# Kernel optimization log

Measured on AMD Instinct MI355X. Metric: run time of the kernel, lower is better.

The kernel has to match this reference:

```python
import math
import jax
import jax.numpy as jnp
from jax import lax
import numpy as np

D_MODEL = 1024
BATCH = 4
SEQ = 8192
DEPTH = 2

GRID_W = 64
HEAD_DIM = 64
N_BRANCH = 4
BRANCH_W = 256
Q_BLOCK = 128
ROPE_THETA = 10000.0
EPS = 1e-6
NEG_INF = -1e30

MLA_HEADS = 4
MLA_Q_LORA = 256
MLA_KV_LORA = 128
MLA_NOPE = 64
MLA_ROPE = 32
MLA_V = 64

GQA_HEADS = 4
GQA_KV_HEADS = 2

DIL_PATTERNS = ((128, 1), (512, 4), (2048, 16))
DIL_GROUPS = 3
DIL_HEADS = 4

WIN_HEADS = 4
WIN_KV_HEADS = 2
WIN_HALF = 128
WIN_BLOCK = 128

T5_BUCKETS = 32
T5_MAX_DIST = 1024
T5_HEADS = DIL_GROUPS * DIL_HEADS + WIN_HEADS

IN_WIDTHS = (
    MLA_Q_LORA, MLA_KV_LORA, MLA_ROPE,
    GQA_HEADS * HEAD_DIM, GQA_KV_HEADS * HEAD_DIM, GQA_KV_HEADS * HEAD_DIM,
    DIL_GROUPS * DIL_HEADS * HEAD_DIM, DIL_GROUPS * DIL_HEADS * HEAD_DIM, DIL_GROUPS * DIL_HEADS * HEAD_DIM,
    WIN_HEADS * HEAD_DIM, WIN_KV_HEADS * HEAD_DIM, WIN_KV_HEADS * HEAD_DIM,
    N_BRANCH * BRANCH_W,
    N_BRANCH * D_MODEL,
)
IN_WIDTH = sum(IN_WIDTHS)


def rms_norm(x, g):
    xf = x.astype(jnp.float32)
    y = xf * lax.rsqrt(jnp.mean(xf * xf, axis=-1, keepdims=True) + EPS)
    return (y * g.astype(jnp.float32)).astype(x.dtype)


def rope_angles(pos, dim):
    inv = ROPE_THETA ** (-jnp.arange(0, dim, 2, dtype=jnp.float32) / dim)
    return pos.astype(jnp.float32)[:, None] * inv[None, :]


def apply_rope(x, ang):
    half = x.shape[-1] // 2
    xf = x.astype(jnp.float32)
    cos = jnp.cos(ang)[None, :, None, :]
    sin = jnp.sin(ang)[None, :, None, :]
    x1, x2 = xf[..., :half], xf[..., half:]
    return jnp.concatenate([x1 * cos - x2 * sin, x1 * sin + x2 * cos], axis=-1).astype(x.dtype)


def axial_rope(x, ang_row, ang_col):
    half = x.shape[-1] // 2
    return jnp.concatenate([apply_rope(x[..., :half], ang_row), apply_rope(x[..., half:], ang_col)], axis=-1)


def t5_bucket(rel):
    nb = T5_BUCKETS // 2
    max_exact = nb // 2
    n = jnp.abs(rel)
    nf = jnp.maximum(n, 1).astype(jnp.float32)
    large = max_exact + (jnp.log(nf / max_exact) / math.log(T5_MAX_DIST / max_exact)
                         * (nb - max_exact)).astype(jnp.int32)
    large = jnp.minimum(large, nb - 1)
    return jnp.where(rel > 0, nb, 0) + jnp.where(n < max_exact, n, large)


def band_t5_bias(table, block, stride, head_lo, hk, g):
    offs = jnp.arange(3 * block)[None, :] - block - jnp.arange(block)[:, None]
    bias = table[t5_bucket(offs * stride)][..., head_lo:head_lo + hk * g]
    return jnp.transpose(bias, (2, 0, 1)).reshape(hk, g, block, 3 * block).astype(jnp.float32)


def dense_attention(q, k, v):
    b, s, hk, g, d = q.shape
    scale = d ** -0.5
    nblk = s // Q_BLOCK
    qb = jnp.moveaxis(q.reshape(b, nblk, Q_BLOCK, hk, g, d), 1, 0)

    def attend(q_blk):
        logits = jnp.einsum("bqkgd,bskd->bkgqs", q_blk, k).astype(jnp.float32) * scale
        p = jax.nn.softmax(logits, axis=-1).astype(v.dtype)
        return jnp.einsum("bkgqs,bskd->bqkgd", p, v)

    out = lax.map(attend, qb)
    return jnp.moveaxis(out, 0, 1).reshape(b, s, hk, g, v.shape[-1])


def banded_attention(q, k, v, half_window, block, bias, sink):
    b, L, hk, g, d = q.shape
    dv = v.shape[-1]
    scale = d ** -0.5
    nblk = -(-L // block)
    lp = nblk * block
    pad = lp - L
    qp = jnp.pad(q, ((0, 0), (0, pad), (0, 0), (0, 0), (0, 0)))
    kp = jnp.pad(k, ((0, 0), (block, block + pad), (0, 0), (0, 0)))
    vp = jnp.pad(v, ((0, 0), (block, block + pad), (0, 0), (0, 0)))
    valid = jnp.pad(jnp.ones((L,), dtype=bool), (block, block + pad)).reshape(nblk + 2, block)
    kb = kp.reshape(b, nblk + 2, block, hk, d)
    vb = vp.reshape(b, nblk + 2, block, hk, dv)
    kband = jnp.concatenate([kb[:, :-2], kb[:, 1:-1], kb[:, 2:]], axis=2)
    vband = jnp.concatenate([vb[:, :-2], vb[:, 1:-1], vb[:, 2:]], axis=2)
    kvalid = jnp.concatenate([valid[:-2], valid[1:-1], valid[2:]], axis=1)
    offs = jnp.arange(3 * block)[None, :] - block - jnp.arange(block)[:, None]
    mask = (jnp.abs(offs) <= half_window)[None, :, :] & kvalid[:, None, :]
    qb = qp.reshape(b, nblk, block, hk, g, d)
    logits = jnp.einsum("bnqkgd,bnskd->bnkgqs", qb, kband).astype(jnp.float32) * scale + bias
    logits = jnp.where(mask[None, :, None, None], logits, NEG_INF)
    m = jnp.max(logits, axis=-1, keepdims=True)
    if sink is not None:
        sk = sink.astype(jnp.float32)[None, None, :, :, None, None]
        m = jnp.maximum(m, sk)
        e = jnp.exp(logits - m)
        ssum = jnp.sum(e, axis=-1, keepdims=True) + jnp.exp(sk - m)
    else:
        e = jnp.exp(logits - m)
        ssum = jnp.sum(e, axis=-1, keepdims=True)
    p = (e / ssum).astype(v.dtype)
    out = jnp.einsum("bnkgqs,bnskd->bnqkgd", p, vband).reshape(b, lp, hk, g, dv)[:, :L]
    lse = (m + jnp.log(ssum))[..., 0]
    lse = jnp.transpose(lse, (0, 1, 4, 2, 3)).reshape(b, lp, hk, g)[:, :L]
    return out, lse


def dilated_group(q, k, v, dilation, half_steps, bias):
    b, s, h, d = q.shape
    L = s // dilation

    def to_sub(t):
        return t.reshape(b, L, dilation, h, d).transpose(0, 2, 1, 3, 4).reshape(b * dilation, L, h, d)

    out, lse = banded_attention(to_sub(q)[:, :, :, None, :], to_sub(k), to_sub(v),
                                half_steps, half_steps, bias, None)
    out = out[:, :, :, 0].reshape(b, dilation, L, h, d).transpose(0, 2, 1, 3, 4).reshape(b, s, h, d)
    lse = lse[..., 0].reshape(b, dilation, L, h).transpose(0, 2, 1, 3).reshape(b, s, h)
    return out, lse


def setup_inputs(seed: int = 0) -> dict:
    key = jax.random.key(seed)
    ks = jax.random.split(key, 16)
    f32 = jnp.float32

    def nrm(k, shape, scale):
        return jax.random.normal(k, shape, f32) * scale

    def gain(k, shape):
        return 1.0 + 0.05 * jax.random.normal(k, shape, f32)

    return {
        "x": nrm(ks[0], (BATCH, SEQ, D_MODEL), 1.0),
        "norm_g": gain(ks[1], (DEPTH, D_MODEL)),
        "w_in": nrm(ks[2], (DEPTH, D_MODEL, IN_WIDTH), D_MODEL ** -0.5),
        "mla_q_norm_g": gain(ks[3], (DEPTH, MLA_Q_LORA)),
        "mla_kv_norm_g": gain(ks[4], (DEPTH, MLA_KV_LORA)),
        "w_mla_q_up": nrm(ks[5], (DEPTH, MLA_Q_LORA, MLA_HEADS * (MLA_NOPE + MLA_ROPE)), MLA_Q_LORA ** -0.5),
        "w_mla_kv_up": nrm(ks[6], (DEPTH, MLA_KV_LORA, MLA_HEADS * (MLA_NOPE + MLA_V)), MLA_KV_LORA ** -0.5),
        "gqa_q_norm_g": gain(ks[7], (DEPTH, HEAD_DIM)),
        "gqa_k_norm_g": gain(ks[8], (DEPTH, HEAD_DIM)),
        "win_sink": nrm(ks[9], (DEPTH, WIN_HEADS), 0.5),
        "t5_table": nrm(ks[10], (T5_BUCKETS, T5_HEADS), 0.2),
        "w_branch": nrm(ks[11], (DEPTH, N_BRANCH, BRANCH_W, D_MODEL), BRANCH_W ** -0.5),
        "w_out": nrm(ks[12], (DEPTH, D_MODEL, D_MODEL), D_MODEL ** -0.5),
        "final_norm_g": gain(ks[13], (D_MODEL,)),
    }


def reference(x, norm_g, w_in, mla_q_norm_g, mla_kv_norm_g, w_mla_q_up, w_mla_kv_up,
              gqa_q_norm_g, gqa_k_norm_g, win_sink, t5_table, w_branch, w_out, final_norm_g):
    b, s, _ = x.shape
    rows = s // GRID_W
    pos = jnp.arange(s, dtype=jnp.int32)
    row_idx = jnp.repeat(jnp.arange(rows, dtype=jnp.int32), GRID_W)
    col_idx = jnp.tile(jnp.arange(GRID_W, dtype=jnp.int32), rows)
    ang_1d = rope_angles(pos, MLA_ROPE)
    ang_row = rope_angles(row_idx, HEAD_DIM // 2)
    ang_col = rope_angles(col_idx, HEAD_DIM // 2)

    dil_bias = [band_t5_bias(t5_table, w // (2 * r), r, gi * DIL_HEADS, DIL_HEADS, 1)
                for gi, (w, r) in enumerate(DIL_PATTERNS)]
    g_win = WIN_HEADS // WIN_KV_HEADS
    win_bias = band_t5_bias(t5_table, WIN_BLOCK, 1, DIL_GROUPS * DIL_HEADS, WIN_KV_HEADS, g_win)
    split_at = np.cumsum(IN_WIDTHS)[:-1].tolist()
    g_gqa = GQA_HEADS // GQA_KV_HEADS

    for l in range(DEPTH):
        xn = rms_norm(x, norm_g[l])
        proj = xn @ w_in[l]
        (a_q, a_kv, a_kr, b_q, b_k, b_v, c_q, c_k, c_v,
         d_q, d_k, d_v, gate_path, merge_logits) = jnp.split(proj, split_at, axis=-1)

        cq = rms_norm(a_q, mla_q_norm_g[l])
        qa = (cq @ w_mla_q_up[l]).reshape(b, s, MLA_HEADS, MLA_NOPE + MLA_ROPE)
        q_a = jnp.concatenate([qa[..., :MLA_NOPE], apply_rope(qa[..., MLA_NOPE:], ang_1d)], axis=-1)
        ckv = rms_norm(a_kv, mla_kv_norm_g[l])
        kv = (ckv @ w_mla_kv_up[l]).reshape(b, s, MLA_HEADS, MLA_NOPE + MLA_V)
        k_rope = apply_rope(a_kr[:, :, None, :], ang_1d)
        k_a = jnp.concatenate([kv[..., :MLA_NOPE],
                               jnp.broadcast_to(k_rope, (b, s, MLA_HEADS, MLA_ROPE))], axis=-1)
        y_a = dense_attention(q_a[:, :, :, None, :], k_a, kv[..., MLA_NOPE:]).reshape(b, s, MLA_HEADS * MLA_V)

        q_b = axial_rope(rms_norm(b_q.reshape(b, s, GQA_HEADS, HEAD_DIM), gqa_q_norm_g[l]), ang_row, ang_col)
        k_b = axial_rope(rms_norm(b_k.reshape(b, s, GQA_KV_HEADS, HEAD_DIM), gqa_k_norm_g[l]), ang_row, ang_col)
        y_b = dense_attention(q_b.reshape(b, s, GQA_KV_HEADS, g_gqa, HEAD_DIM), k_b,
                              b_v.reshape(b, s, GQA_KV_HEADS, HEAD_DIM)).reshape(b, s, GQA_HEADS * HEAD_DIM)

        cq5 = c_q.reshape(b, s, DIL_GROUPS, DIL_HEADS, HEAD_DIM)
        ck5 = c_k.reshape(b, s, DIL_GROUPS, DIL_HEADS, HEAD_DIM)
        cv5 = c_v.reshape(b, s, DIL_GROUPS, DIL_HEADS, HEAD_DIM)
        outs, lses = [], []
        for gi, (w, r) in enumerate(DIL_PATTERNS):
            o, lse = dilated_group(cq5[:, :, gi], ck5[:, :, gi], cv5[:, :, gi], r, w // (2 * r), dil_bias[gi])
            outs.append(o)
            lses.append(lse)
        alpha = jax.nn.softmax(jnp.stack(lses, axis=0), axis=0)
        y_c = jnp.sum(alpha[..., None] * jnp.stack(outs, axis=0).astype(jnp.float32), axis=0)
        y_c = y_c.astype(x.dtype).reshape(b, s, DIL_HEADS * HEAD_DIM)

        y_d, _ = banded_attention(d_q.reshape(b, s, WIN_KV_HEADS, g_win, HEAD_DIM),
                                  d_k.reshape(b, s, WIN_KV_HEADS, HEAD_DIM),
                                  d_v.reshape(b, s, WIN_KV_HEADS, HEAD_DIM),
                                  WIN_HALF, WIN_BLOCK, win_bias,
                                  win_sink[l].reshape(WIN_KV_HEADS, g_win))
        y_d = y_d.reshape(b, s, WIN_HEADS * HEAD_DIM)

        y = jnp.concatenate([y_a, y_b, y_c, y_d], axis=-1) * jax.nn.silu(gate_path)
        branch = jnp.einsum("bsnc,ncd->bsnd", y.reshape(b, s, N_BRANCH, BRANCH_W), w_branch[l])
        gates = jax.nn.sigmoid(merge_logits.reshape(b, s, N_BRANCH, D_MODEL))
        x = x + jnp.sum(gates * branch, axis=2) @ w_out[l]

    return rms_norm(x, final_norm_g)
```

## Files before the change

### kernel.hip

```cpp
#include <hip/hip_runtime.h>
#include <hip/hip_cooperative_groups.h>
#include <cstdio>
namespace cg = cooperative_groups;

typedef unsigned short bf16_t;
using bf16x8 = __attribute__((ext_vector_type(8))) short;
using f32x4 = __attribute__((ext_vector_type(4))) float;
using u32x4 = __attribute__((ext_vector_type(4))) unsigned;
using f32x16 = __attribute__((ext_vector_type(16))) float;
using bf16x4 = __attribute__((ext_vector_type(4))) short;
#define DI __device__ __forceinline__

constexpr int SEQ = 8192;
constexpr int PW = 4864;
constexpr int C_BQ = 0, C_BK = 256, C_BV = 384, C_CQ = 512, C_CK = 1280, C_CV = 2048, C_DQ = 2816, C_DK = 3072,
              C_DV = 3200, C_GATE = 3328, C_AQ = 4352, C_AKV = 4608, C_AKR = 4736;
constexpr int C_MERGED = 512;

struct Params {
  const float* x; const float* norm_g; const float* w_in; const float* q_norm_g; const float* kv_norm_g;
  const float* w_q_up; const float* w_kv_up; const float* gq_g; const float* gk_g; const float* sink;
  const float* t5; const float* w_branch; const float* w_out; const float* final_g;
  float* out; char* ws;
};
// ... 234 lines not shown
  bf16_t* sA = (bf16_t*)smem; bf16_t* sB = sA + 2 * GST;
  const int mt = tile & 255, nt = tile >> 8;
  f32x4 acc[4][4]; zero_acc<4>(acc);
  gemm_mainloop<4>(acc, P_XN + (size_t)mt * 128 * 1024, 1024, P_W1T + ((size_t)l * 4864 + nt * 128) * 1024, 1024, 1024, sA, sB);
  const int lane = otid() & 63, wid = otid() >> 6, wm = wid >> 1, wn = wid & 1, fr = lane & 15, fq = lane >> 4;
#pragma unroll
  for (int mi = 0; mi < 4; ++mi)
#pragma unroll
    for (int ni = 0; ni < 4; ++ni) {
      size_t row = (size_t)mt * 128 + wm * 64 + mi * 16 + fr; int col = nt * 128 + wn * 64 + ni * 16 + fq * 4;
      uint2 o; o.x = pack2(acc[mi][ni][0], acc[mi][ni][1]); o.y = pack2(acc[mi][ni][2], acc[mi][ni][3]);
      *(uint2*)(P_PROJ + row * PW + col) = o;
    }
}

DI void row_scales(const bf16_t* A, int lda, int K, float* sRow) {
  const int row = otid() >> 1, half = otid() & 1;
  const int per = K >> 1;
  const bf16_t* a = A + (size_t)row * lda + half * per;
  float ss = 0.f;
  for (int c = 0; c < per; c += 8) {
    uint4 u = *(const uint4*)(a + c);
    float f;
    f = BLO(u.x); ss += f * f; f = BHI(u.x); ss += f * f; f = BLO(u.y); ss += f * f; f = BHI(u.y); ss += f * f;
    f = BLO(u.z); ss += f * f; f = BHI(u.z); ss += f * f; f = BLO(u.w); ss += f * f; f = BHI(u.w); ss += f * f;
  }
  ss += __shfl_xor(ss, 1);
  if (half == 0) sRow[row] = rsqrtf(ss / (float)K + 1e-6f);
}
DI void mla_item(const Params& p, int l, int item, char* smem) {
  bf16_t* sA = (bf16_t*)smem; bf16_t* sB = sA + 2 * GST; float* sRow = (float*)(sB + 2 * GST);
  const int lane = otid() & 63, wid = otid() >> 6, wm = wid >> 1, wn = wid & 1, fr = lane & 15, fq = lane >> 4;
  if (item < 768) {
    const int mt = item & 255, nt = item >> 8;
    const bf16_t* A = P_PROJ + (size_t)mt * 128 * PW + C_AQ;
    __syncthreads();
    row_scales(A, PW, 256, sRow);
    f32x4 acc[4][4]; zero_acc<4>(acc);
    gemm_mainloop<4>(acc, A, PW, P_WQT + ((size_t)l * 384 + nt * 128) * 256, 256, 256, sA, sB);
    if (nt < 2) {
#pragma unroll
      for (int mi = 0; mi < 4; ++mi)
#pragma unroll
        for (int ni = 0; ni < 4; ++ni) {
          int rl = wm * 64 + mi * 16 + fr; size_t t = (size_t)mt * 128 + rl; float s = sRow[rl] * QS96;
          int c = nt * 128 + wn * 64 + ni * 16 + fq * 4; int h = c >> 6, d = c & 63;
          uint2 o; o.x = pack2(acc[mi][ni][0] * s, acc[mi][ni][1] * s); o.y = pack2(acc[mi][ni][2] * s, acc[mi][ni][3] * s);
          *(uint2*)(P_QA + t * 384 + h * 96 + d) = o;
        }
    } else {
#pragma unroll
      for (int mi = 0; mi < 4; ++mi)
#pragma unroll
        for (int np = 0; np < 2; ++np) {
          int rl = wm * 64 + mi * 16 + fr; size_t t = (size_t)mt * 128 + rl; float s = sRow[rl] * QS96;
          int pos = (int)(t & (SEQ - 1)); int h = wn * 2 + np;
          const float* cs = P_ROPE + pos * 32 + fq * 4;
          float o1[4], o2[4];
#pragma unroll
          for (int j = 0; j < 4; ++j) {
            float x1 = acc[mi][np * 2][j] * s, x2 = acc[mi][np * 2 + 1][j] * s; float c = cs[j], sn = cs[16 + j];
            o1[j] = x1 * c - x2 * sn; o2[j] = x1 * sn + x2 * c;
          }
          uint2 a; a.x = pack2(o1[0], o1[1]); a.y = pack2(o1[2], o1[3]);
          uint2 b; b.x = pack2(o2[0], o2[1]); b.y = pack2(o2[2], o2[3]);
          *(uint2*)(P_QA + t * 384 + h * 96 + 64 + fq * 4) = a;
          *(uint2*)(P_QA + t * 384 + h * 96 + 80 + fq * 4) = b;
        }
    }
  } else if (item < 768 + 1024) {
    const int it = item - 768; const int mt = it & 255, h = it >> 8;
    const bf16_t* A = P_PROJ + (size_t)mt * 128 * PW + C_AKV;
    __syncthreads();
    row_scales(A, PW, 128, sRow);
    f32x4 acc[4][4]; zero_acc<4>(acc);
    gemm_mainloop<4>(acc, A, PW, P_WKVT + ((size_t)l * 512 + h * 128) * 128, 128, 128, sA, sB);
#pragma unroll
    for (int mi = 0; mi < 4; ++mi)
#pragma unroll
      for (int ni = 0; ni < 4; ++ni) {
        int rl = wm * 64 + mi * 16 + fr; size_t t = (size_t)mt * 128 + rl; float s = sRow[rl];
        int d = ni * 16 + fq * 4;
        uint2 o; o.x = pack2(acc[mi][ni][0] * s, acc[mi][ni][1] * s); o.y = pack2(acc[mi][ni][2] * s, acc[mi][ni][3] * s);
        if (wn == 0) *(uint2*)(P_KA + t * 384 + h * 96 + d) = o;
        else *(uint2*)(P_VA + t * 256 + h * 64 + d) = o;
      }
  } else {
    const int it = item - 1792;
    const int half = lane >> 5, pl = lane & 31;
    for (int i = 0; i < 32; ++i) {
      size_t t = (size_t)it * 128 + wid * 32 + i; int pos = (int)(t & (SEQ - 1));
      bf16_t* row = P_PROJ + t * PW;
#pragma unroll
      for (int s3 = 0; s3 < 3; ++s3) {
        int slot = s3 * 2 + half;
        bf16_t* hp = row + (slot < 4 ? C_BQ + slot * 64 : C_BK + (slot - 4) * 64);
        const float* g = (slot < 4 ? p.gq_g : p.gk_g) + l * 64;
        int d1, fi, ap;
        if (pl < 16) { d1 = pl; fi = pl; ap = pos >> 6; } else { d1 = 32 + (pl - 16); fi = pl - 16; ap = pos & 63; }
        float x1 = bf2f(hp[d1]), x2 = bf2f(hp[d1 + 16]);
        float ss = x1 * x1 + x2 * x2;
#pragma unroll
        for (int o = 16; o; o >>= 1) ss += __shfl_xor(ss, o);
        float sc = rsqrtf(ss * (1.0f / 64.0f) + 1e-6f);
        if (slot < 4) sc *= QS64;
        x1 = x1 * sc * g[d1]; x2 = x2 * sc * g[d1 + 16];
        float c = P_ROPE[ap * 32 + fi], sn = P_ROPE[ap * 32 + 16 + fi];
        hp[d1] = f2bf(x1 * c - x2 * sn); hp[d1 + 16] = f2bf(x1 * sn + x2 * c);
      }
      if (lane < 16) {
        float x1 = bf2f(row[C_AKR + lane]), x2 = bf2f(row[C_AKR + 16 + lane]);
        float c = P_ROPE[pos * 32 + lane], sn = P_ROPE[pos * 32 + 16 + lane];
        bf16_t o1 = f2bf(x1 * c - x2 * sn), o2 = f2bf(x1 * sn + x2 * c);
#pragma unroll
        for (int h = 0; h < 4; ++h) { P_KA[t * 384 + h * 96 + 64 + lane] = o1; P_KA[t * 384 + h * 96 + 80 + lane] = o2; }
      }
    }
  }
}

#define MFMA32(a, b, c) __builtin_amdgcn_mfma_f32_32x32x16_bf16((a), (b), (c), 0, 0, 0)
template <int OFF> DI bf16x4 tr_read(unsigned addr) {
  bf16x4 r; asm volatile("ds_read_b64_tr_b16 %0, %1 offset:%2" : "=&v"(r) : "v"(addr), "i"(OFF) : "memory"); return r;
}
DI float half_swap_max(float v) {
  auto rr = __builtin_amdgcn_permlane32_swap(__float_as_uint(v), __float_as_uint(v), false, false);
  return fmaxf(__uint_as_float(rr[0]), __uint_as_float(rr[1]));
}
DI float half_swap_sum(float v) {
  auto rr = __builtin_amdgcn_permlane32_swap(__float_as_uint(v), __float_as_uint(v), false, false);
  return __uint_as_float(rr[0]) + __uint_as_float(rr[1]);
}
DI bf16x8 pack8(const f32x16& p, int base) {
  u32x4 w = {pack2(p[base + 0], p[base + 1]), pack2(p[base + 2], p[base + 3]), pack2(p[base + 4], p[base + 5]), pack2(p[base + 6], p[base + 7])};
  return __builtin_bit_cast(bf16x8, w);
}
template <int DB, int VLD> DI void pv_block(f32x16& o, unsigned vb, bf16x8 pb0, bf16x8 pb1, bf16x8 pb2, bf16x8 pb3) {
  constexpr int RB = VLD * 2;
  bf16x4 l0 = tr_read<0 * RB + 64 * DB>(vb), h0 = tr_read<8 * RB + 64 * DB>(vb);
  bf16x4 l1 = tr_read<16 * RB + 64 * DB>(vb), h1 = tr_read<24 * RB + 64 * DB>(vb);
  bf16x4 l2 = tr_read<32 * RB + 64 * DB>(vb), h2 = tr_read<40 * RB + 64 * DB>(vb);
  bf16x4 l3 = tr_read<48 * RB + 64 * DB>(vb), h3 = tr_read<56 * RB + 64 * DB>(vb);
  asm volatile("s_waitcnt lgkmcnt(0)" ::: "memory"); __builtin_amdgcn_sched_barrier(0);
  o = MFMA32(__builtin_shufflevector(l0, h0, 0, 1, 2, 3, 4, 5, 6, 7), pb0, o);
  o = MFMA32(__builtin_shufflevector(l1, h1, 0, 1, 2, 3, 4, 5, 6, 7), pb1, o);
  o = MFMA32(__builtin_shufflevector(l2, h2, 0, 1, 2, 3, 4, 5, 6, 7), pb2, o);
  o = MFMA32(__builtin_shufflevector(l3, h3, 0, 1, 2, 3, 4, 5, 6, 7), pb3, o);
}
DI f32x16 splat16(float v) { f32x16 r;
#pragma unroll
  for (int i = 0; i < 16; ++i) r[i] = v;
  return r; }

template <int DQK>
DI void attn_dense_mfma(const bf16_t* Qb, int ldq, const bf16_t* Kb, int ldk, const bf16_t* Vb, int ldv, bf16_t* gate_io, char* smem, bool store) {
  constexpr int NS = DQK / 16, KLD = DQK + 8, VLD = 96, CPR = DQK / 8, NKC = (64 * CPR) / 256;
  constexpr int KBYTES = 64 * KLD * 2, VBYTES = 64 * VLD * 2;
  char* sKc = smem; char* sVc = smem + 2 * KBYTES;
  const int tid = otid(), lane = tid & 63, wid = tid >> 6, r = lane & 31, h = lane >> 5;
  bf16x8 qf[NS];
#pragma unroll
  for (int s = 0; s < NS; ++s) qf[s] = *(const bf16x8*)(Qb + (size_t)(wid * 32 + r) * ldq + 16 * s + 8 * h);
  const bf16_t* kp = Kb + (size_t)(tid >> 2) * ldk + (tid & 3) * (NKC * 8);
  const int kso = ((tid >> 2) * KLD + (tid & 3) * (NKC * 8)) * 2;
  const bf16_t* vp0 = Vb + (size_t)(tid >> 3) * ldv + (tid & 7) * 8;
  const bf16_t* vp1 = vp0 + (size_t)32 * ldv;
  const int vso = ((tid >> 3) * VLD + (tid & 7) * 8) * 2;
  const size_t kstep = (size_t)64 * ldk, vstep = (size_t)64 * ldv;
  u32x4 rk[NKC], rv[2];
#define KLOAD() do { _Pragma("unroll") for (int i = 0; i < NKC; ++i) rk[i] = *(const u32x4*)(kp + i * 8); kp += kstep; } while (0)
#define VLOAD() do { rv[0] = *(const u32x4*)vp0; rv[1] = *(const u32x4*)vp1; vp0 += vstep; vp1 += vstep; } while (0)
#define KSTORE(st) do { _Pragma("unroll") for (int i = 0; i < NKC; ++i) *(u32x4*)(sKc + (st) * KBYTES + kso + i * 16) = rk[i]; } while (0)
#define VSTORE(st) do { *(u32x4*)(sVc + (st) * VBYTES + vso) = rv[0]; *(u32x4*)(sVc + (st) * VBYTES + vso + 32 * VLD * 2) = rv[1]; } while (0)
#define QKT(P0, P1, st) do { \
    const bf16_t* sK = (const bf16_t*)(sKc + (st) * KBYTES) + r * KLD + 8 * h; \
    P0 = negm; P1 = negm; \
    _Pragma("unroll") for (int s = 0; s < NS; ++s) { \
      bf16x8 k0 = *(const bf16x8*)(sK + 16 * s); bf16x8 k1 = *(const bf16x8*)(sK + 32 * KLD + 16 * s); \
      P0 = MFMA32(k0, qf[s], P0); P1 = MFMA32(k1, qf[s], P1); } } while (0)
  const unsigned vb0 = (unsigned)(size_t)sVc + (unsigned)(((4 * h + ((lane & 15) >> 2)) * VLD + 16 * ((lane >> 4) & 1) + 4 * (lane & 3)) * 2);
  f32x16 o0 = splat16(0.f), o1 = splat16(0.f), negm = splat16(0.f);
  f32x16 pa0, pa1, pc0, pc1;
  float m_run = 0.f, l_run = 0.f;
  constexpr int NT = SEQ / 64;
  __syncthreads();
  KLOAD(); VLOAD(); KSTORE(0); VSTORE(0);
  KLOAD(); KSTORE(1);
  __syncthreads();
  QKT(pa0, pa1, 0);
  __syncthreads();
#define STEP(SC0, SC1, SN0, SN1, PAR, FIRST, LK, LV) do { \
    if (LK) KLOAD(); \
    if (LV) VLOAD(); \
    float pm = fmaxf(SC0[0], SC1[0]); \
    _Pragma("unroll") for (int i = 1; i < 16; i += 1) pm = fmaxf(fmaxf(pm, SC0[i]), SC1[i]); \
    pm = half_swap_max(pm); \
    if ((FIRST) || __any(pm > 8.0f)) { \
      float delta; \
      if (FIRST) delta = pm; \
      else { delta = fmaxf(pm, 0.f); float alpha = __builtin_amdgcn_exp2f(-delta); l_run *= alpha; \
        _Pragma("unroll") for (int i = 0; i < 16; ++i) { o0[i] *= alpha; o1[i] *= alpha; } } \
      m_run += delta; \
      _Pragma("unroll") for (int i = 0; i < 16; ++i) { SC0[i] -= delta; SC1[i] -= delta; } \
      negm = splat16(-m_run); \
    } \
    if (LV) QKT(SN0, SN1, (PAR) ^ 1); \
    float ls = 0.f; \
    _Pragma("unroll") for (int i = 0; i < 16; ++i) { SC0[i] = __builtin_amdgcn_exp2f(SC0[i]); SC1[i] = __builtin_amdgcn_exp2f(SC1[i]); ls += SC0[i] + SC1[i]; } \
    l_run += ls; \
    bf16x8 pb0 = pack8(SC0, 0), pb1 = pack8(SC0, 8), pb2 = pack8(SC1, 0), pb3 = pack8(SC1, 8); \
    const unsigned vb = vb0 + (PAR) * VBYTES; \
    pv_block<0, VLD>(o0, vb, pb0, pb1, pb2, pb3); \
    pv_block<1, VLD>(o1, vb, pb0, pb1, pb2, pb3); \
    if (LK) KSTORE(PAR); \
    if (LV) VSTORE((PAR) ^ 1); \
    __syncthreads(); } while (0)
  pc0 = negm; pc1 = negm;
  STEP(pa0, pa1, pc0, pc1, 0, true, 1, 1);
  STEP(pc0, pc1, pa0, pa1, 1, false, 1, 1);
  for (int j = 2; j < NT - 2; j += 2) {
    STEP(pa0, pa1, pc0, pc1, 0, false, 1, 1);
    STEP(pc0, pc1, pa0, pa1, 1, false, 1, 1);
  }
  STEP(pa0, pa1, pc0, pc1, 0, false, 0, 1);
  STEP(pc0, pc1, pa0, pa1, 1, false, 0, 0);
#undef STEP
#undef QKT
#undef KLOAD
#undef VLOAD
#undef KSTORE
#undef VSTORE
  if (!store) return;
  const float inv = 1.0f / half_swap_sum(l_run);
  bf16_t* grow = gate_io + (size_t)(wid * 32 + r) * PW;
#pragma unroll
  for (int db = 0; db < 2; ++db)
#pragma unroll
    for (int g4 = 0; g4 < 4; ++g4) {
      bf16_t* gp = grow + 32 * db + 8 * g4 + 4 * h;
      uint2 u = *(const uint2*)gp;
      float g[4] = {BLO(u.x), BHI(u.x), BLO(u.y), BHI(u.y)};
      float y[4];
#pragma unroll
      for (int e = 0; e < 4; ++e) { float ov = db == 0 ? o0[4 * g4 + e] : o1[4 * g4 + e]; y[e] = ov * inv * g[e] / (1.0f + __expf(-g[e])); }
      uint2 w; w.x = pack2(y[0], y[1]); w.y = pack2(y[2], y[3]);
      *(uint2*)gp = w;
    }
}
DI void dense_item(const Params& p, int combo, int qblk, char* smem, bool store) {
  const int br = combo >> 4, bh = combo & 15, b = bh >> 2, h = bh & 3;
  const size_t t0 = (size_t)b * SEQ + qblk * 128;
  bf16_t* gate_io = P_PROJ + t0 * PW + C_GATE + br * 256 + h * 64;
  if (br == 0)
    attn_dense_mfma<96>(P_QA + t0 * 384 + h * 96, 384, P_KA + (size_t)b * SEQ * 384 + h * 96, 384, P_VA + (size_t)b * SEQ * 256 + h * 64, 256, gate_io, smem, store);
  else
    attn_dense_mfma<64>(P_PROJ + t0 * PW + C_BQ + h * 64, PW, P_PROJ + (size_t)b * SEQ * PW + C_BK + (h >> 1) * 64, PW,
                        P_PROJ + (size_t)b * SEQ * PW + C_BV + (h >> 1) * 64, PW, gate_io, smem, store);
}

template <int W, bool SINK>
DI void attn_band_mfma(const bf16_t* Qb, size_t ldq, const bf16_t* Kb, const bf16_t* Vb, size_t ldk, int L, int i0,
                       const float* lut_g, float sink2, bf16_t* outp, size_t ldo, float* lse_out, size_t ldl, char* smem) {
  constexpr int NS = 4, KLD = 72, VLD = 96, NTW = (128 + 2 * W) / 64, LUTN = 2 * W + 1;
  constexpr int KBYTES = 64 * KLD * 2, VBYTES = 64 * VLD * 2;
  char* sKc = smem; char* sVc = smem + 2 * KBYTES; float* sLut = (float*)(smem + 2 * KBYTES + 2 * VBYTES);
  const int tid = otid(), lane = tid & 63, wid = tid >> 6, r = lane & 31, h = lane >> 5;
  __syncthreads();
  for (int e = tid; e < LUTN; e += 256) sLut[e] = lut_g[e];
  const int qi = i0 + wid * 32 + r;
  bf16x8 qf[NS];
#pragma unroll
  for (int s = 0; s < NS; ++s) qf[s] = *(const bf16x8*)(Qb + (size_t)qi * ldq + 16 * s + 8 * h);
  const int srow = tid >> 3, scc = tid & 7;
  u32x4 rk[2], rv[2];
#define BLOAD(k0) do { \
    rk[0] = *(const u32x4*)(Kb + (size_t)((k0) + srow) * ldk + scc * 8); rk[1] = *(const u32x4*)(Kb + (size_t)((k0) + srow + 32) * ldk + scc * 8); \
    rv[0] = *(const u32x4*)(Vb + (size_t)((k0) + srow) * ldk + scc * 8); rv[1] = *(const u32x4*)(Vb + (size_t)((k0) + srow + 32) * ldk + scc * 8); } while (0)
#define BSTORE(st) do { \
    *(u32x4*)(sKc + (st) * KBYTES + (srow * KLD + scc * 8) * 2) = rk[0]; *(u32x4*)(sKc + (st) * KBYTES + ((srow + 32) * KLD + scc * 8) * 2) = rk[1]; \
    *(u32x4*)(sVc + (st) * VBYTES + (srow * VLD + scc * 8) * 2) = rv[0]; *(u32x4*)(sVc + (st) * VBYTES + ((srow + 32) * VLD + scc * 8) * 2) = rv[1]; } while (0)
  const unsigned vb0 = (unsigned)(size_t)sVc + (unsigned)(((4 * h + ((lane & 15) >> 2)) * VLD + 16 * ((lane >> 4) & 1) + 4 * (lane & 3)) * 2);
  f32x16 o0 = splat16(0.f), o1 = splat16(0.f);
  float m_run = SINK ? sink2 : 0.f, l_run = (SINK && h == 0) ? 1.f : 0.f;
  bool seen = SINK;
  f32x16 negm = splat16(-m_run);
  const int lo = (i0 == 0) ? W / 64 : 0, hi = (i0 + 128 >= L) ? NTW - W / 64 : NTW;
  BLOAD(i0 - W + 64 * lo); BSTORE(0);
  __syncthreads();
  for (int j = lo; j < hi; ++j) {
    const int cur = (j - lo) & 1, k0 = i0 - W + 64 * j;
    if (j + 1 < hi) BLOAD(k0 + 64);
    const bf16_t* sK = (const bf16_t*)(sKc + cur * KBYTES);
    f32x16 p0 = negm, p1 = negm;
#pragma unroll
    for (int s = 0; s < NS; ++s) {
      bf16x8 k0f = *(const bf16x8*)(sK + r * KLD + 16 * s + 8 * h);
      bf16x8 k1f = *(const bf16x8*)(sK + (32 + r) * KLD + 16 * s + 8 * h);
      p0 = MFMA32(k0f, qf[s], p0);
      p1 = MFMA32(k1f, qf[s], p1);
    }
    const int offb = k0 + 4 * h - qi + W;
    float pm = -1e30f;
#pragma unroll
    for (int i = 0; i < 16; ++i) {
      int idx0 = offb + (i & 3) + 8 * (i >> 2), idx1 = idx0 + 32;
      int c0 = min(max(idx0, 0), 2 * W), c1 = min(max(idx1, 0), 2 * W);
      float b0 = sLut[c0], b1 = sLut[c1];
      p0[i] = ((unsigned)idx0 <= (unsigned)(2 * W)) ? p0[i] + b0 : -1e30f;
      p1[i] = ((unsigned)idx1 <= (unsigned)(2 * W)) ? p1[i] + b1 : -1e30f;
      pm = fmaxf(pm, fmaxf(p0[i], p1[i]));
    }
    pm = half_swap_max(pm);
    const bool has = pm > -1e29f;
    float delta = 0.f;
    if (has) { if (!seen) delta = pm; else if (pm > 8.0f) delta = pm; }
    if (__any(delta != 0.f)) {
      float alpha = seen ? __builtin_amdgcn_exp2f(-delta) : 1.0f;
      l_run *= alpha; m_run += delta;
#pragma unroll
      for (int i = 0; i < 16; ++i) { o0[i] *= alpha; o1[i] *= alpha; p0[i] -= delta; p1[i] -= delta; }
      negm = splat16(-m_run);
    }
    seen = seen || has;
    float ls = 0.f;
#pragma unroll
    for (int i = 0; i < 16; ++i) { p0[i] = __builtin_amdgcn_exp2f(p0[i]); p1[i] = __builtin_amdgcn_exp2f(p1[i]); ls += p0[i] + p1[i]; }
    l_run += ls;
    bf16x8 pb0 = pack8(p0, 0), pb1 = pack8(p0, 8), pb2 = pack8(p1, 0), pb3 = pack8(p1, 8);
    const unsigned vb = vb0 + cur * VBYTES;
    pv_block<0, VLD>(o0, vb, pb0, pb1, pb2, pb3);
    pv_block<1, VLD>(o1, vb, pb0, pb1, pb2, pb3);
    if (j + 1 < hi) BSTORE(cur ^ 1);
    __syncthreads();
  }
#undef BLOAD
#undef BSTORE
  const float ltot = half_swap_sum(l_run);
  const float inv = 1.0f / ltot;
  bf16_t* orow = outp + (size_t)qi * ldo;
  if (!SINK && h == 0) lse_out[(size_t)qi * ldl] = m_run + __log2f(ltot);
#pragma unroll
  for (int db = 0; db < 2; ++db)
#pragma unroll
    for (int g4 = 0; g4 < 4; ++g4) {
      bf16_t* gp = orow + 32 * db + 8 * g4 + 4 * h;
      float y[4];
      if (SINK) {
        uint2 u = *(const uint2*)gp;
        float g[4] = {BLO(u.x), BHI(u.x), BLO(u.y), BHI(u.y)};
#pragma unroll
        for (int e = 0; e < 4; ++e) { float ov = db == 0 ? o0[4 * g4 + e] : o1[4 * g4 + e]; y[e] = ov * inv * g[e] / (1.0f + __expf(-g[e])); }
      } else {
#pragma unroll
        for (int e = 0; e < 4; ++e) { float ov = db == 0 ? o0[4 * g4 + e] : o1[4 * g4 + e]; y[e] = ov * inv; }
      }
      uint2 w; w.x = pack2(y[0], y[1]); w.y = pack2(y[2], y[3]);
      *(uint2*)gp = w;
    }
}
DI void band_item(const Params& p, int l, int idx, char* smem) {
  if (idx < 3072) {
    const int g = idx >> 10, rem = idx & 1023, h = rem & 3, rem2 = rem >> 2, b = rem2 >> 6, u = rem2 & 63;
    const int sh = 2 * g, rr = 1 << sh;
    const int rho = u & (rr - 1), qblk = u >> sh;
    const size_t tok0 = (size_t)b * SEQ + rho;
    bf16_t* base = P_PROJ + tok0 * PW + g * 256 + h * 64;
    attn_band_mfma<64, false>(base + C_CQ, (size_t)rr * PW, base + C_CK, base + C_CV, (size_t)rr * PW, SEQ >> sh, qblk * 128,
                              P_LUTC + (g * 4 + h) * 129, 0.f, base + C_CQ, (size_t)rr * PW, P_LSE + tok0 * 12 + g * 4 + h, (size_t)rr * 12, smem);
  } else {
    const int it = idx - 3072, hq = it & 3, rem = it >> 2, b = rem >> 6, qblk = rem & 63;
    bf16_t* base = P_PROJ + (size_t)b * SEQ * PW;
    attn_band_mfma<128, true>(base + C_DQ + hq * 64, PW, base + C_DK + (hq >> 1) * 64, base + C_DV + (hq >> 1) * 64, PW, SEQ, qblk * 128,
                              P_LUTD + hq * 257, p.sink[l * 4 + hq] * LOG2E, base + C_GATE + 768 + hq * 64, PW, nullptr, 0, smem);
  }
}
DI void combine_c(const Params& p) {
  for (size_t u = (size_t)blockIdx.x * 256 + otid(); u < (size_t)32768 * 32; u += (size_t)gridDim.x * 256) {
    const size_t t = u >> 5; const int h = (int)(u >> 3) & 3, ch = (int)u & 7;
    const float* ls = P_LSE + t * 12 + h;
    float l0 = ls[0], l1 = ls[4], l2 = ls[8];
    float mx = fmaxf(l0, fmaxf(l1, l2));
    float a0 = __builtin_amdgcn_exp2f(l0 - mx), a1 = __builtin_amdgcn_exp2f(l1 - mx), a2 = __builtin_amdgcn_exp2f(l2 - mx);
    float inv = 1.0f / (a0 + a1 + a2); a0 *= inv; a1 *= inv; a2 *= inv;
    const bf16_t* row = P_PROJ + t * PW;
    uint4 x0 = *(const uint4*)(row + C_CQ + h * 64 + ch * 8), x1 = *(const uint4*)(row + C_CQ + 256 + h * 64 + ch * 8),
          x2 = *(const uint4*)(row + C_CQ + 512 + h * 64 + ch * 8);
    bf16_t* gp = P_PROJ + t * PW + C_GATE + 512 + h * 64 + ch * 8;
    uint4 gu = *(const uint4*)gp;
    unsigned xa[4] = {x0.x, x0.y, x0.z, x0.w}, xb[4] = {x1.x, x1.y, x1.z, x1.w}, xc[4] = {x2.x, x2.y, x2.z, x2.w}, gg[4] = {gu.x, gu.y, gu.z, gu.w};
    unsigned ov[4];
#pragma unroll
    for (int e = 0; e < 4; ++e) {
      float ylo = a0 * BLO(xa[e]) + a1 * BLO(xb[e]) + a2 * BLO(xc[e]);
      float yhi = a0 * BHI(xa[e]) + a1 * BHI(xb[e]) + a2 * BHI(xc[e]);
      float glo = BLO(gg[e]), ghi = BHI(gg[e]);
      ov[e] = pack2(ylo * glo / (1.0f + __expf(-glo)), yhi * ghi / (1.0f + __expf(-ghi)));
    }
    uint4 w; w.x = ov[0]; w.y = ov[1]; w.z = ov[2]; w.w = ov[3];
    *(uint4*)gp = w;
  }
}

DI void merge_tile(const Params& p, int l, int tile, char* smem) {
  bf16_t* sA = (bf16_t*)smem; bf16_t* sB = sA + 2 * GST;
  const int mt = tile & 255, nt = tile >> 8;
  f32x4 accM[4][4]; zero_acc<4>(accM);
#pragma unroll 1
  for (int n = 0; n < 4; ++n) {
    unsigned sg[4][4][2];
    {
      f32x4 accG[4][4]; zero_acc<4>(accG);
      gemm_mainloop<4>(accG, P_XN + (size_t)mt * 128 * 1024, 1024, P_WMT + ((size_t)l * 4096 + n * 1024 + nt * 128) * 1024, 1024, 1024, sA, sB);
#pragma unroll
      for (int mi = 0; mi < 4; ++mi)
#pragma unroll
        for (int ni = 0; ni < 4; ++ni) {
          float s0 = 1.0f / (1.0f + __expf(-accG[mi][ni][0])), s1 = 1.0f / (1.0f + __expf(-accG[mi][ni][1]));
          float s2 = 1.0f / (1.0f + __expf(-accG[mi][ni][2])), s3 = 1.0f / (1.0f + __expf(-accG[mi][ni][3]));
          sg[mi][ni][0] = pack2(s0, s1); sg[mi][ni][1] = pack2(s2, s3);
        }
    }
#pragma unroll
    for (int half = 0; half < 2; ++half) {
      f32x4 accB[4][2]; zero_acc<2>(accB);
      gemm_mainloop<2>(accB, P_PROJ + (size_t)mt * 128 * PW + C_GATE + n * 256, PW,
                       P_WBT + ((size_t)(l * 4 + n) * 1024 + nt * 128 + half * 32) * 256, 256, 256, sA, sB, 64);
#pragma unroll
      for (int mi = 0; mi < 4; ++mi)
#pragma unroll
        for (int ni = 0; ni < 2; ++ni) {
          const int nn = half * 2 + ni;
          accM[mi][nn][0] += accB[mi][ni][0] * BLO(sg[mi][nn][0]); accM[mi][nn][1] += accB[mi][ni][1] * BHI(sg[mi][nn][0]);
          accM[mi][nn][2] += accB[mi][ni][2] * BLO(sg[mi][nn][1]); accM[mi][nn][3] += accB[mi][ni][3] * BHI(sg[mi][nn][1]);
        }
    }
  }
  const int lane = otid() & 63, wid = otid() >> 6, wm = wid >> 1, wn = wid & 1, fr = lane & 15, fq = lane >> 4;
#pragma unroll
  for (int mi = 0; mi < 4; ++mi)
#pragma unroll
    for (int ni = 0; ni < 4; ++ni) {
      size_t row = (size_t)mt * 128 + wm * 64 + mi * 16 + fr; int col = nt * 128 + wn * 64 + ni * 16 + fq * 4;
      uint2 o; o.x = pack2(accM[mi][ni][0], accM[mi][ni][1]); o.y = pack2(accM[mi][ni][2], accM[mi][ni][3]);
      *(uint2*)(P_PROJ + row * PW + C_MERGED + col) = o;
    }
}

DI void outproj_tile(const Params& p, int l, int tile, char* smem) {
  bf16_t* sA = (bf16_t*)smem; bf16_t* sB = sA + 2 * GST;
  const int mt = tile & 255, nt = tile >> 8;
  f32x4 acc[4][4]; zero_acc<4>(acc);
  gemm_mainloop<4>(acc, P_PROJ + (size_t)mt * 128 * PW + C_MERGED, PW, P_WOT + ((size_t)l * 1024 + nt * 128) * 1024, 1024, 1024, sA, sB);
  const float* xin = l == 0 ? p.x : p.out;
  const int lane = otid() & 63, wid = otid() >> 6, wm = wid >> 1, wn = wid & 1, fr = lane & 15, fq = lane >> 4;
#pragma unroll
  for (int mi = 0; mi < 4; ++mi)
#pragma unroll
    for (int ni = 0; ni < 4; ++ni) {
      size_t row = (size_t)mt * 128 + wm * 64 + mi * 16 + fr; int col = nt * 128 + wn * 64 + ni * 16 + fq * 4;
      float4 xi = *(const float4*)(xin + row * 1024 + col);
      float4 o; o.x = xi.x + acc[mi][ni][0]; o.y = xi.y + acc[mi][ni][1]; o.z = xi.z + acc[mi][ni][2]; o.w = xi.w + acc[mi][ni][3];
      *(float4*)(p.out + row * 1024 + col) = o;
    }
}


#define XB_TMO      128
#define XB_XCNT(j)  (256  + 64 * (j))
#define XB_XSUB(j)  (1280 + 64 * (j))
#define XB_XGEN(j)  (2304 + 64 * (j))
#define XB_TOP      3328
#define XB_TOPGEN   3392
#define XCD_BAR_WORDS 3456
#define XB_SPIN_CAP (1u << 18)
#define LAS __attribute__((address_space(3)))
DI unsigned xb_ld(unsigned* p)              { return __hip_atomic_load(p, __ATOMIC_RELAXED, __HIP_MEMORY_SCOPE_AGENT); }
DI unsigned xb_add(unsigned* p, unsigned v) { return __hip_atomic_fetch_add(p, v, __ATOMIC_RELAXED, __HIP_MEMORY_SCOPE_AGENT); }
DI unsigned xb_xcc_id() { return (unsigned)__builtin_amdgcn_s_getreg((3 << 11) | 20) & 0xFu; }
#define XB_SPIN(cond, bar) do { unsigned _sp = 0; while (cond) { __builtin_amdgcn_s_sleep(1); \
    if ((++_sp & 255u) == 0u) { if (xb_ld(&(bar)[XB_TMO])) break; if (_sp > XB_SPIN_CAP) { atomicAdd(&(bar)[XB_TMO], 1u); break; } } } } while (0)
struct XcdBarrier { unsigned* bar; unsigned x; volatile LAS unsigned* st; };
DI XcdBarrier xcd_barrier_post(unsigned* bar, volatile LAS unsigned* st) {
  XcdBarrier b; b.bar = bar; b.x = xb_xcc_id(); b.st = st;
  if (threadIdx.x == 0) (void)xb_add(&bar[XB_XCNT(b.x)], 1u);
  return b;
}
DI void xcd_barrier_complete(unsigned* bar, unsigned x, unsigned& nloc, unsigned& nx) {
  const unsigned G = gridDim.x * gridDim.y * gridDim.z;
  unsigned sum, cnt, mine, sp = 0u;
  for (;;) {
    sum = 0u; cnt = 0u; mine = 0u;
#pragma unroll
    for (unsigned j = 0; j < 16; ++j) { const unsigned c = xb_ld(&bar[XB_XCNT(j)]); sum += c; cnt += (c > 0u) ? 1u : 0u; mine = (j == x) ? c : mine; }
    if (sum == G) break;
    __builtin_amdgcn_s_sleep(1);
    if ((++sp & 255u) == 0u) { if (xb_ld(&bar[XB_TMO])) break; if (sp > XB_SPIN_CAP) { atomicAdd(&bar[XB_TMO], 1u); break; } }
  }
  nloc = mine > 0u ? mine : 1u; nx = cnt > 0u ? cnt : 1u;
}
DI void xcd_barrier(const XcdBarrier& b) {
  asm volatile("s_waitcnt vmcnt(0)" ::: "memory");
  __syncthreads();
  if (threadIdx.x == 0) {
    unsigned* bar = b.bar;
    __builtin_amdgcn_s_waitcnt(0);
    unsigned nloc = b.st[0], nx = b.st[1];
    if (nloc == 0u) { xcd_barrier_complete(bar, b.x, nloc, nx); b.st[0] = nloc; b.st[1] = nx; }
    const unsigned old = xb_add(&bar[XB_XSUB(b.x)], 1u);
    const unsigned gen = old / nloc;
    if (old + 1u == (gen + 1u) * nloc) {
      __builtin_amdgcn_fence(__ATOMIC_RELEASE, "agent");
      asm volatile("s_waitcnt vmcnt(0)" ::: "memory");
      const unsigned og = xb_add(&bar[XB_TOP], 1u);
      const unsigned tg = og / nx;
      if (og + 1u == (tg + 1u) * nx) xb_add(&bar[XB_TOPGEN], 1u);
      else XB_SPIN(xb_ld(&bar[XB_TOPGEN]) == tg, bar);
      __builtin_amdgcn_fence(__ATOMIC_ACQUIRE, "agent");
      xb_add(&bar[XB_XGEN(b.x)], 1u);
      asm volatile("s_waitcnt vmcnt(0)" ::: "memory");
    } else {
      XB_SPIN(xb_ld(&bar[XB_XGEN(b.x)]) == gen, bar);
      __builtin_amdgcn_fence(__ATOMIC_ACQUIRE, "agent");
      asm volatile("s_waitcnt vmcnt(0)" ::: "memory");
    }
  }
  __syncthreads();
}

DI void run_phase(const Params& p, int ph, char* smem, bool never) {
  const int G = gridDim.x, B = blockIdx.x;
  if (ph == 0) {
    for (int i = B; i < 6097; i += G) prep_item(p, i, (float*)smem);
    for (int i = B; i < 1024; i += G) norm_rows_bf16(p.x, p.norm_g, P_XN, i);
  } else if (ph == 14) {
    for (int i = B; i < 1024; i += G) norm_rows_f32(p.out, p.final_g, i);
  } else if (ph == 7) {
    for (int i = B; i < 1024; i += G) norm_rows_bf16(p.out, p.norm_g + 1024, P_XN, i);
  } else {
    const int l = ph > 7 ? 1 : 0; const int s = ph > 7 ? ph - 8 : ph - 1;
    const int xcd = B & 7, lb = B >> 3, nl = G >> 3;
    if (s == 0) {
      for (int w = lb; w < 64 * 20; w += nl) {
        const int it = w >> 6, l64 = w & 63, a = it / 5, gn = it % 5;
        const int mt = 8 * (xcd + 8 * a) + (l64 & 7), nt = 8 * gn + (l64 >> 3);
        if (nt < 38) inproj_tile(p, l, nt * 256 + mt, smem);
      }
    }
    else if (s == 1) { for (int i = B; i < 2048; i += G) mla_item(p, l, i, smem); }
    else if (s == 2) {
#ifdef REP_DENSE
      for (int w = lb; w < 256; w += nl) dense_item(p, xcd + 8 * (w >> 6), w & 63, smem, never);
#endif
      for (int w = lb; w < 256; w += nl) dense_item(p, xcd + 8 * (w >> 6), w & 63, smem, true);
      for (int i = B; i < 4096; i += G) band_item(p, l, i, smem);
    }
    else if (s == 3) { combine_c(p); }
    else if (s == 4) {
      for (int w = lb; w < 64 * 4; w += nl) {
        const int a = w >> 6, l64 = w & 63;
        const int mt = 8 * (xcd + 8 * a) + (l64 & 7), nt = l64 >> 3;
        merge_tile(p, l, nt * 256 + mt, smem);
      }
    }
    else {
      for (int w = lb; w < 64 * 4; w += nl) {
        const int a = w >> 6, l64 = w & 63;
        const int mt = 8 * (xcd + 8 * a) + (l64 & 7), nt = l64 >> 3;
        outproj_tile(p, l, nt * 256 + mt, smem);
      }
    }
  }
}

__global__ void __launch_bounds__(256, 2) mega(Params p, int ph_lo, int ph_hi) {
  __shared__ __attribute__((aligned(16))) char smem[66048];
  __shared__ uint4 xb_words;
  cg::grid_group grid = cg::this_grid();
  if (threadIdx.x == 0) xb_words = make_uint4(0u, 0u, 0u, 0u);
  __syncthreads();
  XcdBarrier xb = xcd_barrier_post((unsigned*)(p.ws + OFF_BAR), (volatile LAS unsigned*)&xb_words);
  if (ph_hi == 12345) grid.sync();
  for (int ph = ph_lo; ph < ph_hi; ++ph) {
    run_phase(p, ph, smem, ph_hi == 12345);
    if (ph + 1 < ph_hi) xcd_barrier(xb);
  }
}

extern "C" void kernel_launch(void* const* d_in, const int* in_sizes, int n_in, void* d_out, int out_size, void* d_ws,
                              size_t ws_size, hipStream_t stream) {
  Params p{};
  p.x = (const float*)d_in[0]; p.norm_g = (const float*)d_in[1]; p.w_in = (const float*)d_in[2];
  p.q_norm_g = (const float*)d_in[3]; p.kv_norm_g = (const float*)d_in[4]; p.w_q_up = (const float*)d_in[5];
  p.w_kv_up = (const float*)d_in[6]; p.gq_g = (const float*)d_in[7]; p.gk_g = (const float*)d_in[8];
  p.sink = (const float*)d_in[9]; p.t5 = (const float*)d_in[10]; p.w_branch = (const float*)d_in[11];
  p.w_out = (const float*)d_in[12]; p.final_g = (const float*)d_in[13];
  p.out = (float*)d_out;
  p.ws = (char*)d_ws;
  if (WS_NEED > ws_size) { fprintf(stderr, "workspace too small: need %zu have %zu\n", (size_t)WS_NEED, ws_size); return; }

  static int grid_blocks = 0;
  if (!grid_blocks) {
    int dev = 0, cus = 0, per_cu = 0;
    hipGetDevice(&dev);
    hipDeviceGetAttribute(&cus, hipDeviceAttributeMultiprocessorCount, dev);
    hipOccupancyMaxActiveBlocksPerMultiprocessor(&per_cu, mega, 256, 0);
    if (per_cu < 1) per_cu = 1;
    if (per_cu > 2) per_cu = 2;
    grid_blocks = cus * per_cu;
  }
  hipMemsetAsync((char*)d_ws + OFF_BAR, 0, 16384, stream);
  int lo = 0, hi = 15;
  void* args[] = {&p, &lo, &hi};
  hipError_t e = hipLaunchCooperativeKernel((void*)mega, dim3(grid_blocks), dim3(256), args, 0, stream);
  if (e != hipSuccess) fprintf(stderr, "cooperative launch failed: %s (grid %d)\n", hipGetErrorString(e), grid_blocks);
}
```

Measured before the change: 4.992 ms.

## Use fixed softmax max bound for QK-normed GQA branch and rebalance in-projection tiles

For the GQA branch, where q and k are RMS-normalised, a bound on the logits is computed from the gain vectors. When that bound is small enough, attention runs with a fixed max offset, which skips the per-tile running-max reduction and rescaling. Separately, the in-projection work loop is rebuilt so the 38 column tiles are spread over 19 waves instead of 20 with idle slots. The fixed bound depends on the gain magnitudes, and the code falls back to the online-max path when the bound exceeds 60.

```diff
diff --git a/kernel.hip b/kernel.hip
--- a/kernel.hip
+++ b/kernel.hip
@@ -410,8 +410,8 @@
   for (int i = 0; i < 16; ++i) r[i] = v;
   return r; }
 
-template <int DQK>
-DI void attn_dense_mfma(const bf16_t* Qb, int ldq, const bf16_t* Kb, int ldk, const bf16_t* Vb, int ldv, bf16_t* gate_io, char* smem, bool store) {
+template <int DQK, bool FIXEDM>
+DI void attn_dense_mfma(const bf16_t* Qb, int ldq, const bf16_t* Kb, int ldk, const bf16_t* Vb, int ldv, bf16_t* gate_io, char* smem, bool store, float mbound) {
   constexpr int NS = DQK / 16, KLD = DQK + 8, VLD = 96, CPR = DQK / 8, NKC = (64 * CPR) / 256;
   constexpr int KBYTES = 64 * KLD * 2, VBYTES = 64 * VLD * 2;
   char* sKc = smem; char* sVc = smem + 2 * KBYTES;
@@ -437,7 +437,7 @@
       bf16x8 k0 = *(const bf16x8*)(sK + 16 * s); bf16x8 k1 = *(const bf16x8*)(sK + 32 * KLD + 16 * s); \
       P0 = MFMA32(k0, qf[s], P0); P1 = MFMA32(k1, qf[s], P1); } } while (0)
   const unsigned vb0 = (unsigned)(size_t)sVc + (unsigned)(((4 * h + ((lane & 15) >> 2)) * VLD + 16 * ((lane >> 4) & 1) + 4 * (lane & 3)) * 2);
-  f32x16 o0 = splat16(0.f), o1 = splat16(0.f), negm = splat16(0.f);
+  f32x16 o0 = splat16(0.f), o1 = splat16(0.f), negm = splat16(FIXEDM ? -mbound : 0.f);
   f32x16 pa0, pa1, pc0, pc1;
   float m_run = 0.f, l_run = 0.f;
   constexpr int NT = SEQ / 64;
@@ -450,10 +450,11 @@
 #define STEP(SC0, SC1, SN0, SN1, PAR, FIRST, LK, LV) do { \
     if (LK) KLOAD(); \
     if (LV) VLOAD(); \
-    float pm = fmaxf(SC0[0], SC1[0]); \
+    float pm = 0.f; \
+    if (!FIXEDM) { pm = fmaxf(SC0[0], SC1[0]); \
     _Pragma("unroll") for (int i = 1; i < 16; i += 1) pm = fmaxf(fmaxf(pm, SC0[i]), SC1[i]); \
-    pm = half_swap_max(pm); \
-    if ((FIRST) || __any(pm > 8.0f)) { \
+    pm = half_swap_max(pm); } \
+    if (!FIXEDM && ((FIRST) || __any(pm > 8.0f))) { \
       float delta; \
       if (FIRST) delta = pm; \
       else { delta = fmaxf(pm, 0.f); float alpha = __builtin_amdgcn_exp2f(-delta); l_run *= alpha; \
@@ -505,15 +506,26 @@
       *(uint2*)gp = w;
     }
 }
-DI void dense_item(const Params& p, int combo, int qblk, char* smem, bool store) {
+DI void dense_item(const Params& p, int l, int combo, int qblk, char* smem, bool store) {
   const int br = combo >> 4, bh = combo & 15, b = bh >> 2, h = bh & 3;
   const size_t t0 = (size_t)b * SEQ + qblk * 128;
   bf16_t* gate_io = P_PROJ + t0 * PW + C_GATE + br * 256 + h * 64;
+  float bbound = 0.f;
+  if (br != 0) {
+    const int ln = otid() & 63;
+    float gq = fabsf(p.gq_g[l * 64 + ln]), gk = fabsf(p.gk_g[l * 64 + ln]);
+#pragma unroll
+    for (int o = 32; o; o >>= 1) { gq = fmaxf(gq, __shfl_xor(gq, o)); gk = fmaxf(gk, __shfl_xor(gk, o)); }
+    bbound = 64.0f * QS64 * 1.02f * gq * gk + 0.05f;
+  }
   if (br == 0)
-    attn_dense_mfma<96>(P_QA + t0 * 384 + h * 96, 384, P_KA + (size_t)b * SEQ * 384 + h * 96, 384, P_VA + (size_t)b * SEQ * 256 + h * 64, 256, gate_io, smem, store);
-  else
-    attn_dense_mfma<64>(P_PROJ + t0 * PW + C_BQ + h * 64, PW, P_PROJ + (size_t)b * SEQ * PW + C_BK + (h >> 1) * 64, PW,
-                        P_PROJ + (size_t)b * SEQ * PW + C_BV + (h >> 1) * 64, PW, gate_io, smem, store);
+    attn_dense_mfma<96, false>(P_QA + t0 * 384 + h * 96, 384, P_KA + (size_t)b * SEQ * 384 + h * 96, 384, P_VA + (size_t)b * SEQ * 256 + h * 64, 256, gate_io, smem, store, 0.f);
+  else {
+    if (bbound <= 60.0f) attn_dense_mfma<64, true>(P_PROJ + t0 * PW + C_BQ + h * 64, PW, P_PROJ + (size_t)b * SEQ * PW + C_BK + (h >> 1) * 64, PW,
+                        P_PROJ + (size_t)b * SEQ * PW + C_BV + (h >> 1) * 64, PW, gate_io, smem, store, bbound);
+    else attn_dense_mfma<64, false>(P_PROJ + t0 * PW + C_BQ + h * 64, PW, P_PROJ + (size_t)b * SEQ * PW + C_BK + (h >> 1) * 64, PW,
+                        P_PROJ + (size_t)b * SEQ * PW + C_BV + (h >> 1) * 64, PW, gate_io, smem, store, bbound);
+  }
 }
 
 template <int W, bool SINK>
@@ -798,18 +810,20 @@
     const int l = ph > 7 ? 1 : 0; const int s = ph > 7 ? ph - 8 : ph - 1;
     const int xcd = B & 7, lb = B >> 3, nl = G >> 3;
     if (s == 0) {
-      for (int w = lb; w < 64 * 20; w += nl) {
-        const int it = w >> 6, l64 = w & 63, a = it / 5, gn = it % 5;
-        const int mt = 8 * (xcd + 8 * a) + (l64 & 7), nt = 8 * gn + (l64 >> 3);
-        if (nt < 38) inproj_tile(p, l, nt * 256 + mt, smem);
+      for (int w = lb; w < 64 * 19; w += nl) {
+        const int it = w >> 6, l64 = w & 63;
+        int mt, nt;
+        if (it < 16) { const int a = it >> 2, gn = it & 3; mt = 8 * (xcd + 8 * a) + (l64 & 7); nt = 8 * gn + (l64 >> 3); }
+        else { const int q = (it - 16) * 64 + l64; const int ml = q / 6; mt = 8 * (xcd + 8 * (ml >> 3)) + (ml & 7); nt = 32 + q % 6; }
+        inproj_tile(p, l, nt * 256 + mt, smem);
       }
     }
     else if (s == 1) { for (int i = B; i < 2048; i += G) mla_item(p, l, i, smem); }
     else if (s == 2) {
 #ifdef REP_DENSE
-      for (int w = lb; w < 256; w += nl) dense_item(p, xcd + 8 * (w >> 6), w & 63, smem, never);
+      for (int w = lb; w < 256; w += nl) dense_item(p, l, xcd + 8 * (w >> 6), w & 63, smem, never);
 #endif
-      for (int w = lb; w < 256; w += nl) dense_item(p, xcd + 8 * (w >> 6), w & 63, smem, true);
+      for (int w = lb; w < 256; w += nl) dense_item(p, l, xcd + 8 * (w >> 6), w & 63, smem, true);
       for (int i = B; i < 4096; i += G) band_item(p, l, i, smem);
     }
     else if (s == 3) { combine_c(p); }
```

After: 4.917 ms. No clear change (-1.5%).
